# Kernel optimization log

Measured on AMD Instinct MI355X. Metric: run time of the kernel, lower is better.

The kernel has to match this reference:

```python
"""One inference step (DEPTH=1 layer) of a hybrid decoder: parallel gated branches of
(A) gated linear attention (GLA, per-token causal recurrence evaluated chunkwise) and
(B) a causal multi-scale pooling mixer (PoolFormer style), merged by per-channel sigmoid
gates and one output projection, followed by a squared-ReLU MLP, with pre-RMSNorm,
plain residual adds and one final RMSNorm.

Inputs:
  x_prompt   (BATCH, SEQ, D_MODEL)          new sequences, positions 0..SEQ-1
  x_sample   (DEC_BATCH, DEC_SEQ, D_MODEL)  new tokens at positions PAST_LEN..PAST_LEN+DEC_SEQ-1
  state_gla  (DEC_BATCH, GLA_HEADS, GLA_DK, GLA_DV)  GLA recurrent state after PAST_LEN tokens
  state_pool (DEC_BATCH, POOL_BUF, POOL_WIDTH)       last POOL_BUF pooling-branch input rows
  weights (shared by both groups)
Returns the tuple
  (y_prompt   (BATCH, SEQ, D_MODEL),
   y_sample   (DEC_BATCH, DEC_SEQ, D_MODEL),
   new_state_gla_prompt  (BATCH, GLA_HEADS, GLA_DK, GLA_DV),
   new_state_pool_prompt (BATCH, POOL_BUF, POOL_WIDTH),
   new_state_gla_sample  (DEC_BATCH, GLA_HEADS, GLA_DK, GLA_DV),
   new_state_pool_sample (DEC_BATCH, POOL_BUF, POOL_WIDTH))
"""
import jax, jax.numpy as jnp
from jax import lax
import numpy as np

D_MODEL = 2048
BATCH = 4
SEQ = 2048
DEPTH = 1
DEC_BATCH = 128
DEC_SEQ = 8
PAST_LEN = 16384

GLA_HEADS = 4
GLA_DK = D_MODEL // 2 // GLA_HEADS
GLA_DV = D_MODEL // GLA_HEADS
GATE_RANK = 16
GATE_TAU = 16.0
GLA_CHUNK = 64
POOL_WIDTH = D_MODEL // 2
POOL_GROUPS = 4
POOL_GROUP_W = POOL_WIDTH // POOL_GROUPS
POOL_OUT_GROUP_W = D_MODEL // POOL_GROUPS
POOL_WINDOWS = (2, 4, 8, 16)
POOL_BUF = max(POOL_WINDOWS) - 1
D_FF = 4 * D_MODEL
EPS = 1e-6

Q_W = GLA_HEADS * GLA_DK
K_W = GLA_HEADS * GLA_DK
V_W = GLA_HEADS * GLA_DV
R_W = GLA_HEADS * GLA_DV
A_W = GATE_RANK
U_W = POOL_WIDTH
GA_W = D_MODEL
GB_W = D_MODEL
IN_W = Q_W + K_W + V_W + R_W + A_W + U_W + GA_W + GB_W
IN_SPLITS = tuple(int(s) for s in np.cumsum([Q_W, K_W, V_W, R_W, A_W, U_W, GA_W]))


def rmsnorm(x, g):
    xf = x.astype(jnp.float32)
    y = xf * lax.rsqrt(jnp.mean(xf * xf, axis=-1, keepdims=True) + EPS)
    return (y * g.astype(jnp.float32)).astype(x.dtype)


def gla_scan(q, k, v, log_a, s0):
    """Per-token GLA recurrence S_t = diag(a_t) S_{t-1} + k_t^T v_t, o_t = q_t S_t,
    evaluated over blocks of GLA_CHUNK positions (exact, causal within each block).
    q,k,log_a: (B,T,H,DK); v: (B,T,H,DV); s0: (B,H,DK,DV)."""
    B, T = q.shape[0], q.shape[1]
    c = min(GLA_CHUNK, T)
    n = -(-T // c)
    pad = n * c - T

    def blocks(t):
        t = jnp.pad(t.astype(jnp.float32), ((0, 0), (0, pad), (0, 0), (0, 0)))
        return t.reshape(B, n, c, GLA_HEADS, t.shape[-1]).transpose(1, 0, 3, 2, 4)

    mask = jnp.tril(jnp.ones((c, c), dtype=bool))

    def step(S, inp):
        qc, kc, vc, ac = inp
        b = jnp.cumsum(ac, axis=2)
        diff = b[:, :, :, None, :] - b[:, :, None, :, :]
        decay = jnp.exp(jnp.where(mask[:, :, None], diff, -jnp.inf))
        scores = jnp.einsum('bhtd,bhsd,bhtsd->bhts', qc, kc, decay)
        o = (jnp.einsum('bhts,bhsv->bhtv', scores, vc)
             + jnp.einsum('bhtd,bhdv->bhtv', qc * jnp.exp(b), S))
        b_last = b[:, :, -1:, :]
        S_new = (jnp.exp(b_last[:, :, 0, :])[..., None] * S
                 + jnp.einsum('bhsd,bhsv->bhdv', kc * jnp.exp(b_last - b), vc))
        return S_new, o

    S, o = lax.scan(step, s0.astype(jnp.float32),
                    (blocks(q), blocks(k), blocks(v), blocks(log_a)))
    o = o.transpose(1, 0, 3, 2, 4).reshape(B, n * c, GLA_HEADS, GLA_DV)[:, :T]
    return o, S


def multiscale_pool(u, buf, start_pos):
    """Causal trailing-window means (windows 2/4/8/16 on four channel groups) minus the
    token itself, via cumulative sums over [buf; u]. u: (B,T,C); buf: (B,POOL_BUF,C).
    Windows at the sequence start average over the available positions only."""
    T = u.shape[1]
    ext = jnp.concatenate([buf.astype(jnp.float32), u.astype(jnp.float32)], axis=1)
    csum = jnp.pad(jnp.cumsum(ext, axis=1), ((0, 0), (1, 0), (0, 0)))
    pos = start_pos + jnp.arange(T) + 1
    outs = []
    for g, w in enumerate(POOL_WINDOWS):
        lo, hi = g * POOL_GROUP_W, (g + 1) * POOL_GROUP_W
        s = (csum[:, POOL_BUF + 1:POOL_BUF + 1 + T, lo:hi]
             - csum[:, POOL_BUF + 1 - w:POOL_BUF + 1 - w + T, lo:hi])
        cnt = jnp.minimum(pos, w).astype(jnp.float32)[None, :, None]
        outs.append(s / cnt)
    pooled = jnp.concatenate(outs, axis=-1)
    return (pooled - u.astype(jnp.float32)).astype(u.dtype)


def layer(x, s_gla0, pool_buf, start_pos, norm_mix_g, w_in, w_alpha_up, b_alpha,
          gla_norm_g, pool_w, pool_scale, w_out, norm_mlp_g, w_up, w_down, norm_final_g):
    B, T, _ = x.shape
    h = rmsnorm(x, norm_mix_g)
    z = h @ w_in
    q, k, v, r, a_lr, u, ga, gb = jnp.split(z, IN_SPLITS, axis=-1)
    q = q.reshape(B, T, GLA_HEADS, GLA_DK) * (GLA_DK ** -0.5)
    k = k.reshape(B, T, GLA_HEADS, GLA_DK)
    v = v.reshape(B, T, GLA_HEADS, GLA_DV)
    a_logit = (a_lr @ w_alpha_up + b_alpha).astype(jnp.float32)
    log_a = (jax.nn.log_sigmoid(a_logit) / GATE_TAU).reshape(B, T, GLA_HEADS, GLA_DK)
    o, s_gla = gla_scan(q, k, v, log_a, s0=s_gla0)
    o = rmsnorm(o, gla_norm_g).reshape(B, T, V_W).astype(x.dtype)
    o_a = o * jax.nn.silu(r)
    p = multiscale_pool(u, pool_buf, start_pos)
    o_b = jnp.einsum('btgc,gcd->btgd', p.reshape(B, T, POOL_GROUPS, POOL_GROUP_W),
                     pool_w).reshape(B, T, D_MODEL) * pool_scale
    m = jax.nn.sigmoid(ga) * o_a + jax.nn.sigmoid(gb) * o_b
    x = x + m @ w_out
    h2 = rmsnorm(x, norm_mlp_g)
    x = x + jnp.square(jax.nn.relu(h2 @ w_up)) @ w_down
    y = rmsnorm(x, norm_final_g)
    new_buf = jnp.concatenate([pool_buf.astype(u.dtype), u], axis=1)[:, -POOL_BUF:]
    return y, s_gla, new_buf


def setup_inputs(seed: int = 0) -> dict:
    key = jax.random.key(seed)
    ks = jax.random.split(key, 16)
    f32 = jnp.float32
    nrm = lambda k, shape, scale: jax.random.normal(k, shape, f32) * scale
    return {
        "x_prompt": nrm(ks[0], (BATCH, SEQ, D_MODEL), 1.0),
        "x_sample": nrm(ks[1], (DEC_BATCH, DEC_SEQ, D_MODEL), 1.0),
        "state_gla": nrm(ks[2], (DEC_BATCH, GLA_HEADS, GLA_DK, GLA_DV), 1.0),
        "state_pool": nrm(ks[3], (DEC_BATCH, POOL_BUF, POOL_WIDTH), 1.0),
        "norm_mix_g": 1.0 + nrm(ks[4], (D_MODEL,), 0.02),
        "w_in": nrm(ks[5], (D_MODEL, IN_W), D_MODEL ** -0.5),
        "w_alpha_up": nrm(ks[6], (GATE_RANK, Q_W), GATE_RANK ** -0.5),
        "b_alpha": nrm(ks[7], (Q_W,), 0.1),
        "gla_norm_g": 1.0 + nrm(ks[8], (GLA_DV,), 0.02),
        "pool_w": nrm(ks[9], (POOL_GROUPS, POOL_GROUP_W, POOL_OUT_GROUP_W), POOL_GROUP_W ** -0.5),
        "pool_scale": 1.0 + nrm(ks[10], (D_MODEL,), 0.1),
        "w_out": nrm(ks[11], (D_MODEL, D_MODEL), D_MODEL ** -0.5),
        "norm_mlp_g": 1.0 + nrm(ks[12], (D_MODEL,), 0.02),
        "w_up": nrm(ks[13], (D_MODEL, D_FF), D_MODEL ** -0.5),
        "w_down": nrm(ks[14], (D_FF, D_MODEL), D_FF ** -0.5),
        "norm_final_g": 1.0 + nrm(ks[15], (D_MODEL,), 0.02),
    }


def reference(x_prompt, x_sample, state_gla, state_pool, norm_mix_g, w_in, w_alpha_up,
              b_alpha, gla_norm_g, pool_w, pool_scale, w_out, norm_mlp_g, w_up, w_down,
              norm_final_g):
    params = (norm_mix_g, w_in, w_alpha_up, b_alpha, gla_norm_g, pool_w, pool_scale,
              w_out, norm_mlp_g, w_up, w_down, norm_final_g)
    y_p, y_s = x_prompt, x_sample
    s_gla_p = jnp.zeros((BATCH, GLA_HEADS, GLA_DK, GLA_DV), jnp.float32)
    buf_p = jnp.zeros((BATCH, POOL_BUF, POOL_WIDTH), x_prompt.dtype)
    s_gla_s, buf_s = state_gla, state_pool
    for _ in range(DEPTH):
        y_p, s_gla_p, buf_p = layer(y_p, s_gla_p, buf_p, 0, *params)
        y_s, s_gla_s, buf_s = layer(y_s, s_gla_s, buf_s, PAST_LEN, *params)
    return (y_p, y_s, s_gla_p, buf_p, s_gla_s, buf_s)
```

## Files before the change

### kernel.hip

```cpp
#include <hip/hip_runtime.h>
#include <cstdio>
#include <cstdint>

#ifndef PHMASK
#define PHMASK 0x1ff
#endif
#ifndef PROBE_MASK
#define PROBE_MASK 0
#endif
#ifndef PROBE_VAR
#define PROBE_VAR 0
#endif
#ifndef MK_N_LAUNCHES
#define MK_N_LAUNCHES 1
#endif

#define GAS __attribute__((address_space(1)))
#define LAS __attribute__((address_space(3)))
typedef unsigned short bf16;
typedef unsigned v4u __attribute__((ext_vector_type(4)));
typedef unsigned v2u __attribute__((ext_vector_type(2)));
typedef float f32x4 __attribute__((ext_vector_type(4)));
typedef float f32x2 __attribute__((ext_vector_type(2)));
typedef short bf16x8 __attribute__((ext_vector_type(8)));
// ... 188 lines not shown
};
namespace gs {
using namespace pg8;
struct SUnit { int st, pm, pn, kt0, nkt, r, s, late; };
__device__ __forceinline__ bool su_next(int i, int G, int c, SUnit& u) {
    int st = 0, pm = 0, pn = 0, kt0 = 0, nkt = 32, r = 0, sp = 0, late = 0;
    if (G != 256) {
        const long LL = (long)i * G + c; if (LL >= 288 + 288 + 1152 + 288) return false;
        const int L = (int)LL; late = 1;
        if (L < 288) { st = 0; nkt = 4; pm = L >> 3; pn = L & 7; }
        else if (L < 576) { st = 1; pm = (L - 288) >> 3; pn = (L - 288) & 7; }
        else if (L < 1728) { st = 2; pm = (L - 576) >> 5; pn = (L - 576) & 31; }
        else { st = 3; nkt = 128; pm = (L - 1728) >> 3; pn = (L - 1728) & 7; }
    } else {
        const int ty = (c < 160) ? 0 : (c < 192 ? 1 : 2);
        const int last = (ty == 2) ? 7 : 8;
        if (i > last) return false;
        if (i <= 1) { const int x = c & 7, y = c >> 3; st = i; nkt = (i == 0) ? 4 : 32; late = i; pm = 8 * (x >> 1) + (y & 7); pn = 4 * (x & 1) + (y >> 3); }
        else if (i == last) { st = 4; const int x = c & 7; int y;
            if (ty == 2) { const int k = (c - 192) >> 3; y = k >> 1; sp = k & 1; } else if (ty == 1) { y = (c - 160) >> 3; sp = 2; } else { const int k = c >> 3; y = k / 5; sp = 3 + (k - 5 * y); }
            pm = 32 + y; pn = x; r = y * 8 + x;
            kt0 = (sp < 2) ? 22 * sp : (sp == 2 ? 44 : 58 + 14 * (sp - 3)); nkt = (sp < 2) ? 22 : 14; }
        else if (i == last - 1) { st = 3; nkt = 128; const int rank = (ty == 2) ? c - 192 : (ty == 1 ? c - 160 : c), P2 = (ty == 2) ? 4 : (ty == 1 ? 2 : 10), pm0 = (ty == 2) ? 0 : (ty == 1 ? 8 : 12);
            const int x = rank & 7, k = rank >> 3; pn = 2 * (x & 3) + (k & 1); pm = pm0 + (x >> 2) * P2 + (k >> 1); late = (pm >= 24) ? 1 : 0; }
        else if (ty == 1 && i <= 3) { st = i - 2; nkt = (i == 2) ? 4 : 32; late = i - 2; pm = 32 + ((c - 160) >> 3); pn = c & 7; }
        else { st = 2; int j2;
            if (i == 2) { j2 = (ty == 0) ? c : 160 + (c - 192); late = 1; } else if (i == 3) j2 = 224 + ((ty == 0) ? c : 160 + (c - 192)); else j2 = 448 + 256 * (i - 4) + c;
            const int rd = j2 >> 8, jr = j2 & 255, x = jr & 7, y = jr >> 3;
            pm = (rd < 4) ? 8 * rd + (y & 7) : 32 + (y & 3); pn = (rd < 4) ? 4 * x + (y >> 3) : 4 * x + (y >> 2); }
    }
    u.st = st; u.pm = pm; u.pn = pn; u.kt0 = kt0; u.nkt = nkt; u.r = r; u.s = sp; u.late = late;
    return true;
}
struct Ctx { unsigned char* ws; const float* xp; const float* xs; float* out; unsigned* ctl; const float* gn; const float* pscale; const float* gfin; };
__device__ __forceinline__ void st16_wt(__amdgpu_buffer_rsrc_t rs, unsigned off, v4u v) { __builtin_amdgcn_raw_buffer_store_b128(v, rs, off, 0, 16); }
__device__ __forceinline__ void st16_pl(__amdgpu_buffer_rsrc_t rs, unsigned off, v4u v) { __builtin_amdgcn_raw_buffer_store_b128(v, rs, off, 0, 0); }
#define ST16(X_, rs, off, v) st16_wt(rs, off, v)
__device__ __forceinline__ v4u pk8(f32x4 v0, f32x4 v1) { v4u w; w.x = cvt_pk_bf16(v0[0], v0[1]); w.y = cvt_pk_bf16(v0[2], v0[3]); w.z = cvt_pk_bf16(v1[0], v1[1]); w.w = cvt_pk_bf16(v1[2], v1[3]); return w; }
__device__ __forceinline__ float epi_rg(const Ctx& X, const SUnit& u, const f32x4 (&v)[2][2], int ai, int m, int wr, int wc, int fr, int fq) {
    const int row = u.pm * 256 + ai * 128 + wr * 64 + m * 16 + fr, col0 = u.pn * 256 + wc * 32 + 8 * fq;
    if (u.st == 0) {
        const float rs = __builtin_amdgcn_rsqf(((const float*)(X.ctl + CW_SSQ))[row * 4 + (u.pn >> 1)] * (1.f / DV) + EPS);
        const __amdgpu_buffer_rsrc_t rm = __builtin_amdgcn_make_buffer_rsrc((void*)(X.ws + WS_MB), (short)0, (int)((size_t)M * DM * 2), 0x00020000);
        const bf16* OG = (const bf16*)(X.ws + WS_OG); const bf16* Gt = (const bf16*)(X.ws + WS_R); const bf16* GB = (const bf16*)(X.ws + WS_GB);
#pragma unroll
        for (int bj = 0; bj < 2; ++bj) { const size_t o2 = (size_t)row * DM + col0 + bj * 128; const int cc = col0 + bj * 128;
            const v4u xo = *(const v4u*)(OG + o2), xg = *(const v4u*)(Gt + o2), xb = *(const v4u*)(GB + o2);
            const f32x4 n0 = *(const f32x4*)(X.gn + (cc & 511)), n1 = *(const f32x4*)(X.gn + (cc & 511) + 4), p0 = *(const f32x4*)(X.pscale + cc), p1 = *(const f32x4*)(X.pscale + cc + 4);
            const unsigned ao[4] = {xo.x, xo.y, xo.z, xo.w}, ag[4] = {xg.x, xg.y, xg.z, xg.w}, ab[4] = {xb.x, xb.y, xb.z, xb.w};
            f32x4 r0, r1;
#pragma unroll
            for (int j = 0; j < 2; ++j) {
// ... 178 lines not shown
#pragma unroll 1
        for (int t = 0; t < nt; t += 2) {
            const bool last = (t == nt - 2);
            const char* a1 = cA + (size_t)(t + 1) * kstep;
            const char* a2 = last ? nA : cA + (size_t)(t + 2) * kstep; const char* b2 = last ? nB : cB + (size_t)(t + 2) * kstep;
            const char* a3 = a2 + kstep; const char* b3 = b2 + kstep;
            const int lA2 = last ? nlA : clA, lB2 = last ? nlB : clB; const size_t hA2 = (size_t)HALF * lA2 * 2, hB2 = (size_t)HALF * lB2 * 2;
            if (last && early) a_ready(X, nxt);
            PG8_LDB(B0, 0, 0); PG8_LDB(B1, 0, 1); PG8_SCHED; PG8_LDA(At, 0, 0); PG8_STAGE(PG8_SA(1, 1), a1 + hA, RA2, clA);
            PG8_WAIT_V(8); PG8_WAIT_L(0); PG8_BAR; PG8_MMA(0, 0, At, B0); PG8_MMA(0, 1, At, B1); PG8_BAR; PG8_SCHED;
            PG8_LDA(At, 0, 1); PG8_STAGE(PG8_SB(0, 0), b2, RB2, lB2); PG8_STAGE(PG8_SB(0, 1), b2 + hB2, RB2, lB2); PG8_STAGE(PG8_SA(0, 0), a2, RA2, lA2);
            PG8_WAIT_V(8); PG8_WAIT_L(0); PG8_BAR; PG8_MMA(1, 0, At, B0); PG8_MMA(1, 1, At, B1); PG8_BAR; PG8_SCHED;
            PG8_LDB(B0, 1, 0); PG8_LDB(B1, 1, 1); PG8_SCHED; PG8_LDA(At, 1, 0); PG8_STAGE(PG8_SA(0, 1), a2 + hA2, RA2, lA2);
            PG8_WAIT_V(8); PG8_WAIT_L(0); PG8_BAR; PG8_MMA(0, 0, At, B0); PG8_MMA(0, 1, At, B1); PG8_BAR; PG8_SCHED;
            PG8_LDA(At, 1, 1); PG8_STAGE(PG8_SB(1, 0), b3, RB2, lB2); PG8_STAGE(PG8_SB(1, 1), b3 + hB2, RB2, lB2); PG8_STAGE(PG8_SA(1, 0), a3, RA2, lA2);
            PG8_WAIT_V(8); PG8_WAIT_L(0); PG8_BAR; PG8_MMA(1, 0, At, B0); PG8_MMA(1, 1, At, B1);
            if (pend >= 0) { PG8_WAIT_V(0); if (lane == 0) __hip_atomic_fetch_add(X.ctl + pend, 1u, __ATOMIC_RELAXED, __HIP_MEMORY_SCOPE_AGENT); pend = -1; }
            PG8_BAR; PG8_SCHED;
        }
        if (wr == 0) PG8_BAR;
        int fr_ = fr, fq_ = fq; asm volatile("" : "+v"(fr_), "+v"(fq_));
        if (cur.st == 3 && G == 256) {
            LAS float* XP = (LAS float*)(lds + STAGE_BYTES); LAS float* XR = XP + 1024;
            { v4u xr[2][2]; x1_load(X, cur, 0, 0, wr, wc, fr_, fq_, xr[0]);
#pragma unroll
            for (int k = 0; k < 8; ++k) { const int ai = k >> 2, m = k & 3;
                    if (k < 7) x1_load(X, cur, (k + 1) >> 2, (k + 1) & 3, wr, wc, fr_, fq_, xr[(k + 1) & 1]);
                    f32x4 v[2][2] = {{acc[ai][0][m][0], acc[ai][0][m][1]}, {acc[ai][1][m][0], acc[ai][1][m][1]}};
                    const float ss = x2_rg(v, xr[k & 1]);
                    acc[ai][0][m][0] = v[0][0]; acc[ai][0][m][1] = v[0][1]; acc[ai][1][m][0] = v[1][0]; acc[ai][1][m][1] = v[1][1];
                    if (fq_ == 0) XP[(ai * 128 + wr * 64 + m * 16 + fr_) * 4 + wc] = ss; } }
            PG8_WAIT_L(0); PG8_BAR; asm volatile("" ::: "memory");
            float* xs_ = (float*)(X.ws + WS_XS) + (size_t)cur.pm * 2048;
            if (tid < 256) { const f32x4 p4 = *(const LAS f32x4*)(XP + tid * 4); __hip_atomic_store(xs_ + cur.pn * 256 + tid, (p4[0] + p4[1]) + (p4[2] + p4[3]), __ATOMIC_RELAXED, __HIP_MEMORY_SCOPE_AGENT);
                asm volatile("s_waitcnt vmcnt(0)" ::: "memory");
                if (lane == 0) __hip_atomic_fetch_add(X.ctl + CW_CNT7 + 64 * cur.pm, 1u, __ATOMIC_RELAXED, __HIP_MEMORY_SCOPE_AGENT); }
            wait_count(X.ctl + CW_CNT7 + 64 * cur.pm, 32u, X.ctl + CW_TMO);
            if (tid < 256) { float tot = 0.f;
#pragma unroll
                for (int q = 0; q < 8; ++q) tot += xs_[q * 256 + tid];
                XR[tid] = __builtin_amdgcn_rsqf(tot * (1.f / DM) + EPS); }
            PG8_WAIT_L(0); PG8_BAR; asm volatile("" ::: "memory");
#pragma unroll
            for (int ai = 0; ai < 2; ++ai)
#pragma unroll
                for (int m = 0; m < 4; ++m) { const f32x4 v[2][2] = {{acc[ai][0][m][0], acc[ai][0][m][1]}, {acc[ai][1][m][0], acc[ai][1][m][1]}};
                    y_rg(X, cur, v, XR[ai * 128 + wr * 64 + m * 16 + fr_], ai, m, wr, wc, fr_, fq_); asm volatile("" ::: "memory"); }
            PG8_WAIT_L(0); PG8_BAR; asm volatile("" ::: "memory");
        } else if (cur.st != 4) { float olds[8];
            if (cur.st == 1) { f32x4 xa[2][4]; epi1_load(X, cur, 0, 0, wr, wc, fr_, fq_, xa[0]);
#pragma unroll
                for (int k = 0; k < 8; ++k) { const int ai = k >> 2, m = k & 3;
// ... 214 lines not shown
#pragma unroll
    for (int j = 0; j < 8; ++j) gv[j] = ((const f32x4*)F.inp(4))[64 * j + lane];
    bf16* Hb = (bf16*)(ws + WS_H);
    for (int m = gw; m < M; m += NGW) {
        const float* xrow = (m < NP) ? F.inp(0) + (size_t)m * DM : F.inp(1) + (size_t)(m - NP) * DM;
        const f32x4* xr = (const f32x4*)xrow + lane; f32x4 v[8]; float s = 0.f;
#pragma unroll
        for (int j = 0; j < 8; ++j) { v[j] = xr[64 * j]; s += (v[j][0] * v[j][0] + v[j][1] * v[j][1]) + (v[j][2] * v[j][2] + v[j][3] * v[j][3]); }
        const float rs = __builtin_amdgcn_rsqf(wave_sum(s) * (1.f / DM) + EPS);
        v2u* o8 = (v2u*)(Hb + (size_t)m * DM) + lane;
#pragma unroll
        for (int j = 0; j < 8; ++j) { const f32x4 y = v[j] * rs * gv[j]; v2u w; w.x = cvt_pk_bf16(y[0], y[1]); w.y = cvt_pk_bf16(y[2], y[3]); o8[64 * j] = w; }
    }
}

constexpr int QP = 264;
constexpr int VP = 520;
__device__ __forceinline__ void gla_prep_item(Frame& F, int item) {
    const int c = item >> 2, h = item & 3, tid = F.tid, lane = F.lane, wid = F.wave;
    const bool smp = c >= NCH_P; const int r0 = c * 64;
    unsigned char* ws = F.ws;
    LAS bf16* Qs = (LAS bf16*)F.lds; LAS bf16* Ks = Qs + 64 * QP; LAS float* ALRs = (LAS float*)(F.lds + 67584); LAS float* TOT = (LAS float*)(F.lds + 71680); LAS bf16* Vs = (LAS bf16*)(F.lds + 72704);
    const bf16* Qg = (const bf16*)(ws + WS_Q); const bf16* Kg = (const bf16*)(ws + WS_K); const bf16* Vg = (const bf16*)(ws + WS_V);
#pragma unroll
    for (int j = 0; j < 4; ++j) { const int p = tid + 512 * j, row = p >> 5, c16 = p & 31;
        *(LAS v4u*)(Qs + row * QP + c16 * 8) = *(const v4u*)(Qg + (size_t)(r0 + row) * 1024 + h * 256 + c16 * 8);
        *(LAS v4u*)(Ks + row * QP + c16 * 8) = *(const v4u*)(Kg + (size_t)(r0 + row) * 1024 + h * 256 + c16 * 8); }
    if (tid < 256) *(LAS v4u*)(ALRs + tid * 4) = *(const v4u*)((const float*)(ws + WS_ALR) + (size_t)r0 * 16 + tid * 4);
    if (!smp) {
#pragma unroll
        for (int j = 0; j < 8; ++j) { const int p = tid + 512 * j, row = p >> 6, c16 = p & 63;
            *(LAS v4u*)(Vs + row * VP + c16 * 8) = *(const v4u*)(Vg + (size_t)(r0 + row) * 2048 + h * 512 + c16 * 8); } }
    const int d = tid & 255, half = tid >> 8;
    float wup[16];
#pragma unroll
    for (int j = 0; j < 16; ++j) wup[j] = F.inp(6)[j * 1024 + h * 256 + d];
    const float ba = F.inp(7)[h * 256 + d];
    __syncthreads();
    float bl[32]; float run = 0.f;
#pragma unroll
    for (int i = 0; i < 32; ++i) { const int t = 32 * half + i; float a = ba;
#pragma unroll
        for (int j4 = 0; j4 < 4; ++j4) { const f32x4 al = *(const LAS f32x4*)(ALRs + t * 16 + 4 * j4); a += al[0] * wup[4 * j4] + al[1] * wup[4 * j4 + 1] + al[2] * wup[4 * j4 + 2] + al[3] * wup[4 * j4 + 3]; }
        const float la = (fminf(a, 0.f) - __logf(1.f + __expf(-fabsf(a)))) * 0.0625f;
        if (smp && (i & 7) == 0) run = 0.f;
        run += la; bl[i] = run; }
    if (half == 0) TOT[d] = run;
    __syncthreads();
    if (!smp && half == 1) { const float off = TOT[d];
#pragma unroll
        for (int i = 0; i < 32; ++i) bl[i] += off; }
    unsigned kk[16];
#pragma unroll
    for (int i = 0; i < 32; i += 2) {
        const int t = 32 * half + i;
        const float e0 = __expf(bl[i]), e1 = __expf(bl[i + 1]), n0 = __expf(-bl[i]), n1 = __expf(-bl[i + 1]);
        const float q0 = bf2f(Qs[t * QP + d]) * e0, q1 = bf2f(Qs[(t + 1) * QP + d]) * e1;
        const float k0 = bf2f(Ks[t * QP + d]) * n0, k1 = bf2f(Ks[(t + 1) * QP + d]) * n1;
        const unsigned qp = cvt_pk_bf16(q0, q1), kp = cvt_pk_bf16(k0, k1);
        Qs[t * QP + d] = (bf16)(qp & 0xffffu); Qs[(t + 1) * QP + d] = (bf16)(qp >> 16);
// ... 36 lines not shown
    unsigned char* ws = F.ws; const bf16* U = (const bf16*)(ws + WS_U); bf16* PB = (bf16*)(ws + WS_PB); const float* sp = F.inp(3);
    const bool fast = (nb == 192);
    if (fast && bi < 128) {
        const int W = bi * 8 + F.wave, q = W & 3, w = 2 << q, lane = F.lane;
        const int seg = 2 * (W >> 2) + (lane >> 5), ch = (32 * q + (lane & 31)) * 8, row0 = seg * 16, t0 = row0 & (SEQ - 1);
        const bf16* up = U + (size_t)row0 * 1024 + ch; bf16* pp = PB + (size_t)row0 * 1024 + ch;
        float acc[8] = {0.f, 0.f, 0.f, 0.f, 0.f, 0.f, 0.f, 0.f};
#define PL_ACC(vv_, sg) do { const v4u t4_ = (vv_); const unsigned xs_[4] = {t4_.x, t4_.y, t4_.z, t4_.w}; _Pragma("unroll") for (int j = 0; j < 4; ++j) { acc[2 * j] += (sg) * bf2f(xs_[j] & 0xffffu); acc[2 * j + 1] += (sg) * bf2f(xs_[j] >> 16); } } while (0)
        for (int i0 = 1; i0 < w; i0 += 4) { v4u x[4];
#pragma unroll
            for (int k = 0; k < 4; ++k) { const int i = i0 + k; x[k] = *(const v4u*)(up - (size_t)((i < w && t0 - i >= 0) ? i : 0) * 1024); }
#pragma unroll
            for (int k = 0; k < 4; ++k) { const int i = i0 + k; PL_ACC(x[k], (i < w && t0 - i >= 0) ? 1.f : 0.f); } }
#pragma unroll 1
        for (int r0 = 0; r0 < 16; r0 += 4) { v4u xn[4], xl[4];
#pragma unroll
            for (int k = 0; k < 4; ++k) { const int r = r0 + k; xn[k] = *(const v4u*)(up + (size_t)r * 1024); xl[k] = *(const v4u*)(up + (size_t)((r > 0 && t0 + r - w >= 0) ? r - w : r) * 1024); }
#pragma unroll
            for (int k = 0; k < 4; ++k) { const int r = r0 + k, t = t0 + r; PL_ACC(xn[k], 1.f); PL_ACC(xl[k], (r > 0 && t - w >= 0) ? -1.f : 0.f);
                const float ic = __builtin_amdgcn_rcpf((float)((t + 1 < w) ? t + 1 : w)); const unsigned xs[4] = {xn[k].x, xn[k].y, xn[k].z, xn[k].w}; v4u o;
                o.x = cvt_pk_bf16(acc[0] * ic - bf2f(xs[0] & 0xffffu), acc[1] * ic - bf2f(xs[0] >> 16)); o.y = cvt_pk_bf16(acc[2] * ic - bf2f(xs[1] & 0xffffu), acc[3] * ic - bf2f(xs[1] >> 16));
                o.z = cvt_pk_bf16(acc[4] * ic - bf2f(xs[2] & 0xffffu), acc[5] * ic - bf2f(xs[2] >> 16)); o.w = cvt_pk_bf16(acc[6] * ic - bf2f(xs[3] & 0xffffu), acc[7] * ic - bf2f(xs[3] >> 16));
                *(v4u*)(pp + (size_t)r * 1024) = o; } }
#undef PL_ACC
    }
    const int sh0 = fast ? (bi < 128 ? bi : 128 + 3 * (bi - 128)) : bi, nsh = fast ? (bi < 128 ? 1 : 3) : 1, NT = (fast ? 320 : nb) * 512;
    for (int sh = sh0; sh < sh0 + nsh; ++sh)
    for (int idx = sh * 512 + F.tid + (fast ? NP * 128 : 0); idx < M * 128; idx += NT) {
        const int row = idx >> 7, cg = idx & 127, ch = cg * 8, w = 2 << (cg >> 5);
        int t, nvalid; const float* hist = sp; float cnt;
        if (row < NP) { t = row & (SEQ - 1); nvalid = (t + 1 < w) ? t + 1 : w; cnt = (float)nvalid; }
        else { const int rs = row - NP; t = rs & 7; nvalid = (t + 1 < w) ? t + 1 : w; cnt = (float)w; hist = sp + (size_t)((rs >> 3) * 15 + 15) * 1024 + ch; }
        v4u xu[16];
#pragma unroll
        for (int i = 0; i < 16; ++i) xu[i] = *(const v4u*)(U + (size_t)(row - (i < nvalid ? i : 0)) * 1024 + ch);
        float acc[8] = {0.f, 0.f, 0.f, 0.f, 0.f, 0.f, 0.f, 0.f};
        if (row >= NP && nvalid < w) {
            for (int i = nvalid; i < w; ++i) { const float* q = hist + (ptrdiff_t)(t - i) * 1024; const f32x4 a = *(const f32x4*)q, bb = *(const f32x4*)(q + 4);
#pragma unroll
                for (int j = 0; j < 4; ++j) { acc[j] += a[j]; acc[4 + j] += bb[j]; } } }
        float u0[8];
#pragma unroll
        for (int i = 0; i < 16; ++i) { const float mk = (i < nvalid) ? 1.f : 0.f; const unsigned xs[4] = {xu[i].x, xu[i].y, xu[i].z, xu[i].w};
#pragma unroll
            for (int j = 0; j < 4; ++j) { const float a = bf2f(xs[j] & 0xffffu), b = bf2f(xs[j] >> 16); acc[2 * j] += a * mk; acc[2 * j + 1] += b * mk; if (i == 0) { u0[2 * j] = a; u0[2 * j + 1] = b; } } }
        const float ic = __builtin_amdgcn_rcpf(cnt); v4u o;
        o.x = cvt_pk_bf16(acc[0] * ic - u0[0], acc[1] * ic - u0[1]); o.y = cvt_pk_bf16(acc[2] * ic - u0[2], acc[3] * ic - u0[3]);
        o.z = cvt_pk_bf16(acc[4] * ic - u0[4], acc[5] * ic - u0[5]); o.w = cvt_pk_bf16(acc[6] * ic - u0[6], acc[7] * ic - u0[7]);
        *(v4u*)(PB + (size_t)row * 1024 + ch) = o;
    }
    float* out = F.out;
// ... 27 lines not shown
    for (int i = 0; i < 8; ++i) { S[i][0] = (f32x4){0.f, 0.f, 0.f, 0.f}; S[i][1] = (f32x4){0.f, 0.f, 0.f, 0.f}; }
    v4u pq[4], pk[4], pp, pv[2]; float pe = 0.f;
    const unsigned t16 = (unsigned)tid * 16u, qoff = (unsigned)(tid >> 5) * 2048u + (unsigned)(tid & 31) * 16u;
    const unsigned lq = (unsigned)(tid >> 5) * (QP * 2) + (unsigned)(tid & 31) * 16u, lk = (unsigned)(tid >> 3) * (KP * 2) + (unsigned)(tid & 7) * 16u;
#define CH_LOAD_A(n) do { const int ci_ = b * 32 + (n); const char* qb_ = (const char*)QTg + ((size_t)ci_ * 65536 + h * 256) * 2; const char* pb_ = (const char*)PSg + (size_t)(ci_ * 4 + h) * 8192; \
        _Pragma("unroll") for (int j = 0; j < 4; ++j) pq[j] = *(const v4u*)(qb_ + j * 32768 + qoff); \
        pp = *(const v4u*)(pb_ + t16); } while (0)
#define CH_LOAD_B(n) do { const int ci_ = b * 32 + (n); const char* kb_ = (const char*)KTTg + (size_t)(ci_ * 4 + h) * 32768; const char* vb_ = (const char*)VTg + ((size_t)(ci_ * 4 + h) * 512 + vs * 128) * 128; \
        _Pragma("unroll") for (int j = 0; j < 4; ++j) pk[j] = *(const v4u*)(kb_ + j * 8192 + t16); \
        _Pragma("unroll") for (int j = 0; j < 2; ++j) pv[j] = *(const v4u*)(vb_ + j * 8192 + t16); \
        if (tid < 256) pe = *(const float*)((const char*)(EBg + (size_t)ci_ * 1024 + h * 256) + (unsigned)tid * 4u); } while (0)
#define CH_LDG(n, grp) do { const int ci_ = b * 32 + (n); const char* qb_ = (const char*)QTg + ((size_t)ci_ * 65536 + h * 256) * 2; const char* pb_ = (const char*)PSg + (size_t)(ci_ * 4 + h) * 8192; \
        const char* kb_ = (const char*)KTTg + (size_t)(ci_ * 4 + h) * 32768; const char* vb_ = (const char*)VTg + ((size_t)(ci_ * 4 + h) * 512 + vs * 128) * 128; \
        if ((grp) == 0) { pq[0] = *(const v4u*)(qb_ + qoff); pq[1] = *(const v4u*)(qb_ + 32768 + qoff); pk[0] = *(const v4u*)(kb_ + t16); } \
        if ((grp) == 1) { pq[2] = *(const v4u*)(qb_ + 2 * 32768 + qoff); pq[3] = *(const v4u*)(qb_ + 3 * 32768 + qoff); pk[1] = *(const v4u*)(kb_ + 8192 + t16); } \
        if ((grp) == 2) { pk[2] = *(const v4u*)(kb_ + 2 * 8192 + t16); pk[3] = *(const v4u*)(kb_ + 3 * 8192 + t16); pp = *(const v4u*)(pb_ + t16); } \
        if ((grp) == 3) { pv[0] = *(const v4u*)(vb_ + t16); pv[1] = *(const v4u*)(vb_ + 8192 + t16); if (tid < 256) pe = *(const float*)((const char*)(EBg + (size_t)ci_ * 1024 + h * 256) + (unsigned)tid * 4u); } \
        asm volatile("" ::: "memory"); } while (0)
#define CH_STORE() do { \
        _Pragma("unroll") for (int j = 0; j < 4; ++j) { *(LAS v4u*)((LAS char*)Qs + j * (16 * QP * 2) + lq) = pq[j]; *(LAS v4u*)((LAS char*)Kt + j * (64 * KP * 2) + lk) = pk[j]; } \
        *(LAS v4u*)((LAS char*)Ps + lk) = pp; \
        _Pragma("unroll") for (int j = 0; j < 2; ++j) *(LAS v4u*)((LAS char*)Vt + j * (64 * KP * 2) + lk) = pv[j]; \
        if (tid < 256) EB[tid] = pe; } while (0)
    CH_LOAD_A(0); CH_LOAD_B(0); CH_STORE(); __syncthreads();
    for (int n = 0; n < 32; ++n) {
        const bool ldn = (n + 1 < 32) && !(pvar & 4);
        if (ldn) CH_LDG(n + 1, 0);
        f32x4 oT[2][4];
#pragma unroll
        for (int vt = 0; vt < 2; ++vt)
#pragma unroll
            for (int tt = 0; tt < 4; ++tt) oT[vt][tt] = (f32x4){0.f, 0.f, 0.f, 0.f};
        {
            bf16x8 qf[4], va[2], pb[4];
#define CH_QLOAD(dst, ks_) do { _Pragma("unroll") for (int tt = 0; tt < 4; ++tt) { const LAS bf16* qp = Qs + (16 * tt + c) * QP + dbase + 32 * (ks_) + 4 * g; \
                const v2u q0 = *(const LAS v2u*)qp, q1 = *(const LAS v2u*)(qp + 16); dst[tt] = __builtin_bit_cast(bf16x8, ((v4u){q0.x, q0.y, q1.x, q1.y})); } } while (0)
#pragma unroll
            for (int ks = 0; ks < 4; ++ks) {
                if (ks == 2 && ldn) CH_LDG(n + 1, 1);
                CH_QLOAD(qf, ks);
                if (ks == 3) {
#pragma unroll
                    for (int vt = 0; vt < 2; ++vt) va[vt] = *(const LAS bf16x8*)(Vt + (32 * vg + 16 * vt + c) * KP + 32 * dh + 8 * g);
#pragma unroll
                    for (int tt = 0; tt < 4; ++tt) pb[tt] = *(const LAS bf16x8*)(Ps + (16 * tt + c) * KP + 32 * dh + 8 * g); }
                bf16x8 sa[2];
// ... 1 lines not shown
                for (int vt = 0; vt < 2; ++vt) { const f32x4 lo = S[2 * ks][vt], hi = S[2 * ks + 1][vt];
                    v4u w; w.x = cvt_pk_bf16(lo[0], lo[1]); w.y = cvt_pk_bf16(lo[2], lo[3]); w.z = cvt_pk_bf16(hi[0], hi[1]); w.w = cvt_pk_bf16(hi[2], hi[3]); sa[vt] = __builtin_bit_cast(bf16x8, w); }
#pragma unroll
                for (int tt = 0; tt < 4; ++tt)
#pragma unroll
                    for (int vt = 0; vt < 2; ++vt) oT[vt][tt] = __builtin_amdgcn_mfma_f32_16x16x32_bf16(sa[vt], qf[tt], oT[vt][tt], 0, 0, 0);
            }
#undef CH_QLOAD
#pragma unroll
            for (int tt = 0; tt < 4; ++tt)
#pragma unroll
                for (int vt = 0; vt < 2; ++vt) oT[vt][tt] = __builtin_amdgcn_mfma_f32_16x16x32_bf16(va[vt], pb[tt], oT[vt][tt], 0, 0, 0);
        }
        if (ldn) CH_LDG(n + 1, 2);
        {
#pragma unroll
            for (int vt = 0; vt < 2; ++vt)
#pragma unroll
                for (int t2 = 0; t2 < 2; ++t2) { const int tt = 2 * (1 - dh) + t2;
#pragma unroll
                    for (int r = 0; r < 4; ++r) Ored[((dh * 4 + vg) * 16 + (vt * 2 + t2) * 4 + r) * 64 + lane] = (dh == 0) ? oT[vt][2 + t2][r] : oT[vt][t2][r]; } }
        __syncthreads();
        if (ldn) CH_LDG(n + 1, 3);
        {
            bf16x8 vb[2][2], ka[4];
#define CH_KLOAD(dst, ks_, mg_) do { _Pragma("unroll") for (int q = 0; q < 4; ++q) dst[q] = *(const LAS bf16x8*)(Kt + (dbase + 16 * (4 * (mg_) + q) + c) * KP + 32 * (ks_) + 8 * g); } while (0)
#pragma unroll
            for (int ks = 0; ks < 2; ++ks)
#pragma unroll
                for (int vt = 0; vt < 2; ++vt) vb[ks][vt] = *(const LAS bf16x8*)(Vt + (32 * vg + 16 * vt + c) * KP + 32 * ks + 8 * g);
#pragma unroll
            for (int st = 0; st < 4; ++st) { const int ks = st >> 1, mg = st & 1;
                CH_KLOAD(ka, ks, mg);
#pragma unroll
                for (int q = 0; q < 4; ++q)
#pragma unroll
                    for (int vt = 0; vt < 2; ++vt) S[4 * mg + q][vt] = __builtin_amdgcn_mfma_f32_16x16x32_bf16(ka[q], vb[ks][vt], S[4 * mg + q][vt], 0, 0, 0); }
#undef CH_KLOAD
        }
#pragma unroll
        for (int md = 0; md < 8; ++md) { const f32x4 e = *(const LAS f32x4*)(EB + dbase + 16 * md + 4 * g); S[md][0] *= e; S[md][1] *= e; }
        {
            const int rowb = b * SEQ + n * 64;
            char* ogb = (char*)OG + ((size_t)rowb * 2048 + h * 512 + vs * 128 + 32 * vg) * 2; char* sqb = (char*)(SSQ + (size_t)rowb * 4 + h);
            const unsigned ogl = (unsigned)c * 4096u + (unsigned)g * 8u, sql = (unsigned)c * 16u;
#pragma unroll
            for (int t2 = 0; t2 < 2; ++t2) { float ss = 0.f; const int tt = 2 * dh + t2;
#pragma unroll
                for (int vt = 0; vt < 2; ++vt) { f32x4 o = (dh == 0) ? oT[vt][t2] : oT[vt][2 + t2];
#pragma unroll
                    for (int r = 0; r < 4; ++r) { o[r] += Ored[(((1 - dh) * 4 + vg) * 16 + (vt * 2 + t2) * 4 + r) * 64 + lane]; ss += o[r] * o[r]; }
                    v2u w; w.x = cvt_pk_bf16(o[0], o[1]); w.y = cvt_pk_bf16(o[2], o[3]);
                    *(v2u*)(ogb + tt * 65536 + vt * 32 + ogl) = w; }
                ss += __shfl_xor(ss, 16); ss += __shfl_xor(ss, 32);
                if (g == 0) atomicAdd((float*)(sqb + tt * 256 + sql), ss); } }
        __syncthreads();
        if (n + 1 < 32 && !(pvar & 4)) { CH_STORE(); }
        __syncthreads();
    }
#undef CH_LOAD_A
#undef CH_LOAD_B
#undef CH_STORE
    float* sg = F.out + OUT_SGP + (size_t)(b * 4 + h) * 256 * 512;
#pragma unroll
    for (int md = 0; md < 8; ++md)
#pragma unroll
        for (int vt = 0; vt < 2; ++vt)
#pragma unroll
            for (int r = 0; r < 4; ++r) sg[(size_t)(dbase + 16 * md + 4 * g + r) * 512 + vs * 128 + 32 * vg + 16 * vt + c] = S[md][vt][r];
}
__device__ __forceinline__ void gla_sample_unit(Frame& F, int u, float* SSQ) {
    const int b = u >> 3, h = (u >> 1) & 3, vh = u & 1, tid = F.tid, lane = F.lane, wid = F.wave;
    unsigned char* ws = F.ws;
    const int row0 = NP + b * 8, cs = NCH_P + (b >> 3), si = (b & 7) * 8;
    const float* Sin = F.inp(2) + (size_t)(b * 4 + h) * 256 * 512 + vh * 256 + 4 * lane;
    float* Sout = F.out + OUT_SGS + (size_t)(b * 4 + h) * 256 * 512 + vh * 256 + 4 * lane;
    f32x4 sva[4], svb[4], svc[4];
#define SMP_LOAD(dst, r_) do { _Pragma("unroll") for (int j = 0; j < 4; ++j) dst[j] = __builtin_nontemporal_load((const f32x4*)(Sin + (size_t)(wid + 8 * ((r_) + j)) * 512)); } while (0)
    SMP_LOAD(sva, 0); SMP_LOAD(svb, 4); SMP_LOAD(svc, 8);
    LAS float* QK = (LAS float*)F.lds; LAS float* EBs = (LAS float*)(F.lds + 16384); LAS float* Ored = (LAS float*)(F.lds + 17408);
    { const int d = tid & 255;
        if (tid < 256) { const bf16* qt = (const bf16*)(ws + WS_QT) + (size_t)row0 * 1024 + h * 256 + d; f32x4 a, bq;
#pragma unroll
            for (int t = 0; t < 4; ++t) { a[t] = bf2f(qt[(size_t)t * 1024]); bq[t] = bf2f(qt[(size_t)(t + 4) * 1024]); }
            *(LAS f32x4*)(QK + d * 16) = a; *(LAS f32x4*)(QK + d * 16 + 4) = bq;
// ... 16 lines not shown
    SMP_COMP(svb, 4); SMP_LOAD(svb, 16);
    SMP_COMP(svc, 8); SMP_LOAD(svc, 20);
    SMP_COMP(sva, 12); SMP_LOAD(sva, 24);
    SMP_COMP(svb, 16); SMP_LOAD(svb, 28);
    SMP_COMP(svc, 20);
    SMP_COMP(sva, 24);
    SMP_COMP(svb, 28);
#undef SMP_LOAD
#undef SMP_COMP
#pragma unroll
    for (int t = 0; t < 8; ++t) *(LAS f32x4*)(Ored + (wid * 8 + t) * 256 + 4 * lane) = o[t];
    __syncthreads();
    { const int t = wid; f32x4 ot = (f32x4){0.f, 0.f, 0.f, 0.f};
#pragma unroll
        for (int w = 0; w < 8; ++w) ot += *(const LAS f32x4*)(Ored + (w * 8 + t) * 256 + 4 * lane);
        const v4u px = *(const v4u*)((const bf16*)(ws + WS_PS) + ((size_t)(cs * 4 + h) * 64 + si + t) * 64 + si);
        const float pr[8] = {bf2f(px.x & 0xffffu), bf2f(px.x >> 16), bf2f(px.y & 0xffffu), bf2f(px.y >> 16), bf2f(px.z & 0xffffu), bf2f(px.z >> 16), bf2f(px.w & 0xffffu), bf2f(px.w >> 16)};
#pragma unroll
        for (int s = 0; s < 8; ++s) ot += v[s] * pr[s];
        v2u w2; w2.x = cvt_pk_bf16(ot[0], ot[1]); w2.y = cvt_pk_bf16(ot[2], ot[3]);
        *(v2u*)((bf16*)(ws + WS_OG) + (size_t)(row0 + t) * 2048 + h * 512 + vh * 256 + 4 * lane) = w2;
        const float ss = wave_sum((ot[0] * ot[0] + ot[1] * ot[1]) + (ot[2] * ot[2] + ot[3] * ot[3]));
        if (lane == 0) atomicAdd(SSQ + (size_t)(row0 + t) * 4 + h, ss); }
    __syncthreads();
}

__device__ __forceinline__ void final_norm(Frame& F, float* dst) {
    const int gw = F.vcu * NWAVES + F.wave, NGW = F.G * NWAVES, lane = F.lane; const float* SSQ2 = (const float*)(F.ctl + CW_SSQ2);
    f32x4 gv[8];
#pragma unroll
    for (int j = 0; j < 8; ++j) gv[j] = ((const f32x4*)F.inp(15))[64 * j + lane];
    for (int m = gw; m < M; m += NGW) { const float rs = __builtin_amdgcn_rsqf(SSQ2[m] * (1.f / DM) + EPS); const f32x4* xr = (const f32x4*)(F.out + OUT_Y + (size_t)m * DM) + lane; f32x4* xw = (f32x4*)(dst + (size_t)m * DM) + lane;
#pragma unroll
        for (int j = 0; j < 8; ++j) xw[64 * j] = xr[64 * j] * rs * gv[j]; }
}

struct Args { const float* in[16]; float* out; unsigned char* ws; int ph_lo, ph_hi; };
__global__ void __launch_bounds__(NWAVES * 64, 2) mk_fwd(Args args) {
    extern __shared__ __attribute__((aligned(16))) unsigned char lds[];
    Frame F;
    F.lds = (LAS unsigned char*)lds; F.MISC = (volatile LAS unsigned*)(F.lds + MISC_OFF);
    F.tid = threadIdx.x; F.lane = F.tid & 63; F.wave = __builtin_amdgcn_readfirstlane(F.tid >> 6);
    F.G = gridDim.x; { const int bx = blockIdx.x; F.vcu = (F.G % 8 == 0) ? (bx % 8) * (F.G / 8) + bx / 8 : bx; }
    F.out = args.out; F.ws = args.ws; F.ctl = (unsigned*)(args.ws + WS_CTL);
    for (int u = F.tid; u < (LDS_BYTES - LDSCTL_OFF) / 4; u += NWAVES * 64) ((LAS unsigned*)(F.lds + LDSCTL_OFF))[u] = 0u;
    __syncthreads();
    if (F.tid < 16) ((LAS unsigned long long*)(F.lds + PTAB_OFF))[F.tid] = (unsigned long long)args.in[F.tid];
// ... 14 lines not shown
    if (IN(0)) for (int r = 0; r < REPS(0); ++r) { p0_prologue(F, 0, F.vcu * NWAVES + F.wave, F.G * NWAVES); REPBAR(0, r); } SEAM(0);
    if (IN(1)) for (int r = 0; r < REPS(1); ++r) { pg8::Gemm g{(const bf16*)(ws + WS_H), (const bf16*)(ws + WS_WIN), DM, DM, DM, 0}; pg8::StaticOrder S; S.init(M, NIN, F.G, bx);
        EpiIn E{ws}; pg8::gemm_phase(F.lds, g, S, E);
        if (LASTREP(1, r)) {
            const int nt_ = (M / 256) * (NIN / 256), full = nt_ / F.G, rem = nt_ - full * F.G;
            __syncthreads();
            if (rem == 0 || rem >= F.G) p0_prologue(F, 1, bx * NWAVES + F.wave, F.G * NWAVES);
            else if (bx >= rem) p0_prologue(F, 1, (bx - rem) * NWAVES + F.wave, (F.G - rem) * NWAVES); }
        REPBAR(1, r); } SEAM(1);
    if (IN(2)) for (int r = 0; r < REPS(2); ++r) { for (int it = bx; it < NCH * 4; it += F.G) gla_prep_item(F, it);
        { const int n3 = NCH * 4 - 2 * F.G;
          if (F.G == 256 && n3 > 0 && n3 < F.G) { if (bx >= n3) pool_prep(F, bx - n3, F.G - n3); } else pool_prep(F, bx, F.G); }
        REPBAR(2, r); } SEAM(2);
    if (IN(3))
#pragma unroll
    for (int r = 0; r < REPS(3); ++r) {
        float* SSQ = LASTREP(3, r) ? (float*)(F.ctl + CW_SSQ) : dummy;
        const int pv = LASTREP(3, r) ? 0 : PROBE_VAR;
        if (!(pv & 2)) {
        if (bx < 64) gla_chain(F, bx, SSQ, pv);
        }
        __syncthreads();
        if (!(pv & 1))
        for (;;) { if (F.tid == 0) F.MISC[0] = atomicAdd(F.ctl + CW_WORK + 64 * r, 1u); __syncthreads(); const int u = (int)F.MISC[0]; __syncthreads(); if (u >= 1024) break; gla_sample_unit(F, u, SSQ); }
        REPBAR(3, r);
    }
    if (IN(3) && IN(5)) xcd_barrier(bar);
    if (IN(5)) { gs::Ctx X{ws, F.inp(0), F.inp(1), F.out, F.ctl, F.inp(8), F.inp(10), F.inp(15)}; gs::gemm_stream(F.lds, X, F.G, bx); }
    if (IN(5) && IN(8) && F.G != 256) xcd_barrier(bar);
    if (IN(8) && F.G != 256) { final_norm(F, F.out + OUT_Y); }
#undef IN
#undef SEAM
#undef REPS
#undef LASTREP
#undef REPBAR
}

extern "C" void kernel_launch(void* const* d_in, const int* in_sizes, int n_in, void* d_out, int out_size, void* d_ws, size_t ws_size, hipStream_t stream) {
    static int grid = 0;
    if (grid == 0) {
        if (n_in != 16 || (size_t)out_size != OUT_END || ws_size < WS_END) { fprintf(stderr, "kernel_launch: unexpected shapes (n_in %d, out %d, ws %zu); nothing launched\n", n_in, out_size, ws_size); grid = -1; return; }
        int dev = 0, cus = 0, per_cu = 0;
        if (hipGetDevice(&dev) != hipSuccess || hipDeviceGetAttribute(&cus, hipDeviceAttributeMultiprocessorCount, dev) != hipSuccess) { grid = -1; return; }
        if (hipFuncSetAttribute((const void*)mk_fwd, hipFuncAttributeMaxDynamicSharedMemorySize, LDS_BYTES) != hipSuccess) { fprintf(stderr, "kernel_launch: hipFuncSetAttribute failed\n"); grid = -1; return; }
        if (hipOccupancyMaxActiveBlocksPerMultiprocessor(&per_cu, (const void*)mk_fwd, NWAVES * 64, LDS_BYTES) != hipSuccess || per_cu < 1) { fprintf(stderr, "kernel_launch: occupancy query says %d blocks per CU; nothing launched\n", per_cu); (void)hipGetLastError(); grid = -1; return; }
        grid = cus;
        if (grid < 72 || grid > 4096) { fprintf(stderr, "kernel_launch: unexpected CU count %d\n", cus); grid = -1; return; }
// ... 14 lines not shown
```

Measured before the change: 1.214 ms.

## Prefetch loads into registers, split chain stores, prefetch work-queue tickets, remap tiles

Several unrelated latency-hiding tweaks land together. GLA prep now loads Q/K/V/ALR tiles into registers before writing them to LDS. The x1 epilogue loads all eight fragments up front, the chunk chain splits its LDS stores into Q, P and KV parts placed at different points, and the sample work loop fetches the next ticket atomically while processing the current unit. The pooling fast path gets a dedicated decode-tail loop, and the st2/st3 tile mapping for round 3 is reordered with a different late threshold. These aim to hide global-load and atomic latency and improve scheduling, at the cost of higher register pressure and more complex sync, including a removed trailing barrier.

After: 1.207 ms. No clear change (-0.6%).

```diff
diff --git a/kernel.hip b/kernel.hip
--- a/kernel.hip
+++ b/kernel.hip
@@ -234,12 +234,13 @@
             pm = 32 + y; pn = x; r = y * 8 + x;
             kt0 = (sp < 2) ? 22 * sp : (sp == 2 ? 44 : 58 + 14 * (sp - 3)); nkt = (sp < 2) ? 22 : 14; }
         else if (i == last - 1) { st = 3; nkt = 128; const int rank = (ty == 2) ? c - 192 : (ty == 1 ? c - 160 : c), P2 = (ty == 2) ? 4 : (ty == 1 ? 2 : 10), pm0 = (ty == 2) ? 0 : (ty == 1 ? 8 : 12);
-            const int x = rank & 7, k = rank >> 3; pn = 2 * (x & 3) + (k & 1); pm = pm0 + (x >> 2) * P2 + (k >> 1); late = (pm >= 24) ? 1 : 0; }
+            const int x = rank & 7, k = rank >> 3; pn = 2 * (x & 3) + (k & 1); pm = pm0 + (x >> 2) * P2 + (k >> 1); late = (pm >= 30) ? 1 : 0; }
         else if (ty == 1 && i <= 3) { st = i - 2; nkt = (i == 2) ? 4 : 32; late = i - 2; pm = 32 + ((c - 160) >> 3); pn = c & 7; }
         else { st = 2; int j2;
             if (i == 2) { j2 = (ty == 0) ? c : 160 + (c - 192); late = 1; } else if (i == 3) j2 = 224 + ((ty == 0) ? c : 160 + (c - 192)); else j2 = 448 + 256 * (i - 4) + c;
             const int rd = j2 >> 8, jr = j2 & 255, x = jr & 7, y = jr >> 3;
-            pm = (rd < 4) ? 8 * rd + (y & 7) : 32 + (y & 3); pn = (rd < 4) ? 4 * x + (y >> 3) : 4 * x + (y >> 2); }
+            pm = (rd < 4) ? 8 * rd + (y & 7) : 32 + (y & 3); pn = (rd < 4) ? 4 * x + (y >> 3) : 4 * x + (y >> 2);
+            if (rd == 3) { if (y < 24) { pm = 24 + y % 6; pn = 4 * x + y / 6; } else { pm = 30 + (y & 1); pn = 4 * x + ((y - 24) >> 1); } } }
     }
     u.st = st; u.pm = pm; u.pn = pn; u.kt0 = kt0; u.nkt = nkt; u.r = r; u.s = sp; u.late = late;
     return true;
@@ -464,12 +465,13 @@
         int fr_ = fr, fq_ = fq; asm volatile("" : "+v"(fr_), "+v"(fq_));
         if (cur.st == 3 && G == 256) {
             LAS float* XP = (LAS float*)(lds + STAGE_BYTES); LAS float* XR = XP + 1024;
-            { v4u xr[2][2]; x1_load(X, cur, 0, 0, wr, wc, fr_, fq_, xr[0]);
+            { v4u xr[8][2];
+#pragma unroll
+            for (int k = 0; k < 8; ++k) x1_load(X, cur, k >> 2, k & 3, wr, wc, fr_, fq_, xr[k]);
 #pragma unroll
             for (int k = 0; k < 8; ++k) { const int ai = k >> 2, m = k & 3;
-                    if (k < 7) x1_load(X, cur, (k + 1) >> 2, (k + 1) & 3, wr, wc, fr_, fq_, xr[(k + 1) & 1]);
                     f32x4 v[2][2] = {{acc[ai][0][m][0], acc[ai][0][m][1]}, {acc[ai][1][m][0], acc[ai][1][m][1]}};
-                    const float ss = x2_rg(v, xr[k & 1]);
+                    const float ss = x2_rg(v, xr[k]);
                     acc[ai][0][m][0] = v[0][0]; acc[ai][0][m][1] = v[0][1]; acc[ai][1][m][0] = v[1][0]; acc[ai][1][m][1] = v[1][1];
                     if (fq_ == 0) XP[(ai * 128 + wr * 64 + m * 16 + fr_) * 4 + wc] = ss; } }
             PG8_WAIT_L(0); PG8_BAR; asm volatile("" ::: "memory");
@@ -730,20 +732,29 @@
     unsigned char* ws = F.ws;
     LAS bf16* Qs = (LAS bf16*)F.lds; LAS bf16* Ks = Qs + 64 * QP; LAS float* ALRs = (LAS float*)(F.lds + 67584); LAS float* TOT = (LAS float*)(F.lds + 71680); LAS bf16* Vs = (LAS bf16*)(F.lds + 72704);
     const bf16* Qg = (const bf16*)(ws + WS_Q); const bf16* Kg = (const bf16*)(ws + WS_K); const bf16* Vg = (const bf16*)(ws + WS_V);
+    const int d = tid & 255, half = tid >> 8;
+    typedef const __attribute__((address_space(1))) float* gfp;
+    const gfp wp = (gfp)F.inp(6), bp = (gfp)F.inp(7);
+    float wup[16];
+#pragma unroll
+    for (int j = 0; j < 16; ++j) wup[j] = wp[j * 1024 + h * 256 + d];
+    const float ba = bp[h * 256 + d];
+    v4u xq[4], xk[4], xv[8], xa = (v4u){0u, 0u, 0u, 0u};
 #pragma unroll
     for (int j = 0; j < 4; ++j) { const int p = tid + 512 * j, row = p >> 5, c16 = p & 31;
-        *(LAS v4u*)(Qs + row * QP + c16 * 8) = *(const v4u*)(Qg + (size_t)(r0 + row) * 1024 + h * 256 + c16 * 8);
-        *(LAS v4u*)(Ks + row * QP + c16 * 8) = *(const v4u*)(Kg + (size_t)(r0 + row) * 1024 + h * 256 + c16 * 8); }
-    if (tid < 256) *(LAS v4u*)(ALRs + tid * 4) = *(const v4u*)((const float*)(ws + WS_ALR) + (size_t)r0 * 16 + tid * 4);
+        xq[j] = *(const v4u*)(Qg + (size_t)(r0 + row) * 1024 + h * 256 + c16 * 8); xk[j] = *(const v4u*)(Kg + (size_t)(r0 + row) * 1024 + h * 256 + c16 * 8); }
+    if (tid < 256) xa = *(const v4u*)((const float*)(ws + WS_ALR) + (size_t)r0 * 16 + tid * 4);
     if (!smp) {
 #pragma unroll
-        for (int j = 0; j < 8; ++j) { const int p = tid + 512 * j, row = p >> 6, c16 = p & 63;
-            *(LAS v4u*)(Vs + row * VP + c16 * 8) = *(const v4u*)(Vg + (size_t)(r0 + row) * 2048 + h * 512 + c16 * 8); } }
-    const int d = tid & 255, half = tid >> 8;
-    float wup[16];
-#pragma unroll
-    for (int j = 0; j < 16; ++j) wup[j] = F.inp(6)[j * 1024 + h * 256 + d];
-    const float ba = F.inp(7)[h * 256 + d];
+        for (int j = 0; j < 8; ++j) { const int p = tid + 512 * j, row = p >> 6, c16 = p & 63; xv[j] = *(const v4u*)(Vg + (size_t)(r0 + row) * 2048 + h * 512 + c16 * 8); } }
+    asm volatile("" ::: "memory");
+#pragma unroll
+    for (int j = 0; j < 4; ++j) { const int p = tid + 512 * j, row = p >> 5, c16 = p & 31;
+        *(LAS v4u*)(Qs + row * QP + c16 * 8) = xq[j]; *(LAS v4u*)(Ks + row * QP + c16 * 8) = xk[j]; }
+    if (tid < 256) *(LAS v4u*)(ALRs + tid * 4) = xa;
+    if (!smp) {
+#pragma unroll
+        for (int j = 0; j < 8; ++j) { const int p = tid + 512 * j, row = p >> 6, c16 = p & 63; *(LAS v4u*)(Vs + row * VP + c16 * 8) = xv[j]; } }
     __syncthreads();
     float bl[32]; float run = 0.f;
 #pragma unroll
@@ -826,11 +837,31 @@
                 o.x = cvt_pk_bf16(acc[0] * ic - bf2f(xs[0] & 0xffffu), acc[1] * ic - bf2f(xs[0] >> 16)); o.y = cvt_pk_bf16(acc[2] * ic - bf2f(xs[1] & 0xffffu), acc[3] * ic - bf2f(xs[1] >> 16));
                 o.z = cvt_pk_bf16(acc[4] * ic - bf2f(xs[2] & 0xffffu), acc[5] * ic - bf2f(xs[2] >> 16)); o.w = cvt_pk_bf16(acc[6] * ic - bf2f(xs[3] & 0xffffu), acc[7] * ic - bf2f(xs[3] >> 16));
                 *(v4u*)(pp + (size_t)r * 1024) = o; } }
+    }
+    if (fast && bi >= 128) {
+        if (F.wave < 4) { const int pair = (F.wave * 64 + (bi - 128)) * 64 + F.lane, sb = pair >> 7, cg = pair & 127, ch = cg * 8, w = 2 << (cg >> 5);
+            const bf16* up = U + (size_t)(NP + sb * 8) * 1024 + ch; bf16* pp = PB + (size_t)(NP + sb * 8) * 1024 + ch; const float* hist = sp + (size_t)(sb * 15 + 15) * 1024 + ch;
+            float acc[8] = {0.f, 0.f, 0.f, 0.f, 0.f, 0.f, 0.f, 0.f};
+            for (int i = 1; i < w; ++i) { const float* q = hist - (ptrdiff_t)i * 1024; const f32x4 a = *(const f32x4*)q, bb = *(const f32x4*)(q + 4);
+#pragma unroll
+                for (int j = 0; j < 4; ++j) { acc[j] += a[j]; acc[4 + j] += bb[j]; } }
+            const float ic = __builtin_amdgcn_rcpf((float)w);
+#pragma unroll
+            for (int t = 0; t < 8; ++t) { const v4u x = *(const v4u*)(up + (size_t)t * 1024); PL_ACC(x, 1.f);
+                if (t > 0) { if (t - w >= 0) { const v4u y = *(const v4u*)(up + (size_t)(t - w) * 1024); PL_ACC(y, -1.f); }
+                    else { const float* q = hist + (ptrdiff_t)(t - w) * 1024; const f32x4 a = *(const f32x4*)q, bb = *(const f32x4*)(q + 4);
+#pragma unroll
+                        for (int j = 0; j < 4; ++j) { acc[j] -= a[j]; acc[4 + j] -= bb[j]; } } }
+                const unsigned xs[4] = {x.x, x.y, x.z, x.w}; v4u o;
+                o.x = cvt_pk_bf16(acc[0] * ic - bf2f(xs[0] & 0xffffu), acc[1] * ic - bf2f(xs[0] >> 16)); o.y = cvt_pk_bf16(acc[2] * ic - bf2f(xs[1] & 0xffffu), acc[3] * ic - bf2f(xs[1] >> 16));
+                o.z = cvt_pk_bf16(acc[4] * ic - bf2f(xs[2] & 0xffffu), acc[5] * ic - bf2f(xs[2] >> 16)); o.w = cvt_pk_bf16(acc[6] * ic - bf2f(xs[3] & 0xffffu), acc[7] * ic - bf2f(xs[3] >> 16));
+                *(v4u*)(pp + (size_t)t * 1024) = o; } }
+    }
 #undef PL_ACC
-    }
     const int sh0 = fast ? (bi < 128 ? bi : 128 + 3 * (bi - 128)) : bi, nsh = fast ? (bi < 128 ? 1 : 3) : 1, NT = (fast ? 320 : nb) * 512;
+    if (!fast)
     for (int sh = sh0; sh < sh0 + nsh; ++sh)
-    for (int idx = sh * 512 + F.tid + (fast ? NP * 128 : 0); idx < M * 128; idx += NT) {
+    for (int idx = sh * 512 + F.tid; idx < M * 128; idx += NT) {
         const int row = idx >> 7, cg = idx & 127, ch = cg * 8, w = 2 << (cg >> 5);
         int t, nvalid; const float* hist = sp; float cnt;
         if (row < NP) { t = row & (SEQ - 1); nvalid = (t + 1 < w) ? t + 1 : w; cnt = (float)nvalid; }
@@ -904,6 +935,12 @@
         *(LAS v4u*)((LAS char*)Ps + lk) = pp; \
         _Pragma("unroll") for (int j = 0; j < 2; ++j) *(LAS v4u*)((LAS char*)Vt + j * (64 * KP * 2) + lk) = pv[j]; \
         if (tid < 256) EB[tid] = pe; } while (0)
+#define CH_STORE_Q() do { _Pragma("unroll") for (int j = 0; j < 4; ++j) *(LAS v4u*)((LAS char*)Qs + j * (16 * QP * 2) + lq) = pq[j]; } while (0)
+#define CH_STORE_QP() do { *(LAS v4u*)((LAS char*)Ps + lk) = pp; } while (0)
+#define CH_STORE_KV() do { \
+        _Pragma("unroll") for (int j = 0; j < 4; ++j) *(LAS v4u*)((LAS char*)Kt + j * (64 * KP * 2) + lk) = pk[j]; \
+        _Pragma("unroll") for (int j = 0; j < 2; ++j) *(LAS v4u*)((LAS char*)Vt + j * (64 * KP * 2) + lk) = pv[j]; \
+        if (tid < 256) EB[tid] = pe; } while (0)
     CH_LOAD_A(0); CH_LOAD_B(0); CH_STORE(); __syncthreads();
     for (int n = 0; n < 32; ++n) {
         const bool ldn = (n + 1 < 32) && !(pvar & 4);
@@ -951,6 +988,7 @@
                     for (int r = 0; r < 4; ++r) Ored[((dh * 4 + vg) * 16 + (vt * 2 + t2) * 4 + r) * 64 + lane] = (dh == 0) ? oT[vt][2 + t2][r] : oT[vt][t2][r]; } }
         __syncthreads();
         if (ldn) CH_LDG(n + 1, 3);
+        if (n + 1 < 32 && !(pvar & 4)) { CH_STORE_Q(); }
         {
             bf16x8 vb[2][2], ka[4];
 #define CH_KLOAD(dst, ks_, mg_) do { _Pragma("unroll") for (int q = 0; q < 4; ++q) dst[q] = *(const LAS bf16x8*)(Kt + (dbase + 16 * (4 * (mg_) + q) + c) * KP + 32 * (ks_) + 8 * g); } while (0)
@@ -969,10 +1007,12 @@
         }
 #pragma unroll
         for (int md = 0; md < 8; ++md) { const f32x4 e = *(const LAS f32x4*)(EB + dbase + 16 * md + 4 * g); S[md][0] *= e; S[md][1] *= e; }
+        if (n + 1 < 32 && !(pvar & 4)) { CH_STORE_QP(); }
         {
             const int rowb = b * SEQ + n * 64;
             char* ogb = (char*)OG + ((size_t)rowb * 2048 + h * 512 + vs * 128 + 32 * vg) * 2; char* sqb = (char*)(SSQ + (size_t)rowb * 4 + h);
             const unsigned ogl = (unsigned)c * 4096u + (unsigned)g * 8u, sql = (unsigned)c * 16u;
+            float ssv[2];
 #pragma unroll
             for (int t2 = 0; t2 < 2; ++t2) { float ss = 0.f; const int tt = 2 * dh + t2;
 #pragma unroll
@@ -981,15 +1021,18 @@
                     for (int r = 0; r < 4; ++r) { o[r] += Ored[(((1 - dh) * 4 + vg) * 16 + (vt * 2 + t2) * 4 + r) * 64 + lane]; ss += o[r] * o[r]; }
                     v2u w; w.x = cvt_pk_bf16(o[0], o[1]); w.y = cvt_pk_bf16(o[2], o[3]);
                     *(v2u*)(ogb + tt * 65536 + vt * 32 + ogl) = w; }
-                ss += __shfl_xor(ss, 16); ss += __shfl_xor(ss, 32);
-                if (g == 0) atomicAdd((float*)(sqb + tt * 256 + sql), ss); } }
+                ss += __shfl_xor(ss, 16); ss += __shfl_xor(ss, 32); ssv[t2] = ss; }
+            if (g < 2) atomicAdd((float*)(sqb + (2 * dh + g) * 256 + sql), g == 0 ? ssv[0] : ssv[1]); }
         __syncthreads();
-        if (n + 1 < 32 && !(pvar & 4)) { CH_STORE(); }
+        if (n + 1 < 32 && !(pvar & 4)) { CH_STORE_KV(); }
         __syncthreads();
     }
 #undef CH_LOAD_A
 #undef CH_LOAD_B
 #undef CH_STORE
+#undef CH_STORE_QP
+#undef CH_STORE_Q
+#undef CH_STORE_KV
     float* sg = F.out + OUT_SGP + (size_t)(b * 4 + h) * 256 * 512;
 #pragma unroll
     for (int md = 0; md < 8; ++md)
@@ -1052,7 +1095,6 @@
         *(v2u*)((bf16*)(ws + WS_OG) + (size_t)(row0 + t) * 2048 + h * 512 + vh * 256 + 4 * lane) = w2;
         const float ss = wave_sum((ot[0] * ot[0] + ot[1] * ot[1]) + (ot[2] * ot[2] + ot[3] * ot[3]));
         if (lane == 0) atomicAdd(SSQ + (size_t)(row0 + t) * 4 + h, ss); }
-    __syncthreads();
 }
 
 __device__ __forceinline__ void final_norm(Frame& F, float* dst) {
@@ -1113,7 +1155,10 @@
         }
         __syncthreads();
         if (!(pv & 1))
-        for (;;) { if (F.tid == 0) F.MISC[0] = atomicAdd(F.ctl + CW_WORK + 64 * r, 1u); __syncthreads(); const int u = (int)F.MISC[0]; __syncthreads(); if (u >= 1024) break; gla_sample_unit(F, u, SSQ); }
+        { unsigned nxtu = 0u; if (F.tid == 0) nxtu = atomicAdd(F.ctl + CW_WORK + 64 * r, 1u);
+        for (;;) { if (F.tid == 0) F.MISC[0] = nxtu; __syncthreads(); const int u = (int)F.MISC[0]; if (u >= 1024) break;
+            if (F.tid == 0) nxtu = atomicAdd(F.ctl + CW_WORK + 64 * r, 1u);
+            gla_sample_unit(F, u, SSQ); } }
         REPBAR(3, r);
     }
     if (IN(3) && IN(5)) xcd_barrier(bar);
```
